# Optimization experiments

Measured on AMD Instinct MI355X. Metric: run time of the kernel, lower is better.

The kernel has to match this reference:

```python
import jax, jax.numpy as jnp
from jax import lax

D_MODEL = 1024
BATCH = 2
SEQ = 16384
DEPTH = 2

GRID_W = 64
RET_HEADS = 4
RET_DK = 128
RET_DV = 128
RET_CHUNK = 128
NA_HEADS = 8
NA_DH = 64
NA_KH = 8
NA_KW = 16
GQA_HEADS = 8
GQA_KV_HEADS = 2
GQA_DH = 64
Q_BLOCK = 128
ROPE_THETA = 10000.0
RMS_EPS = 1e-6
LN_EPS = 1e-5

RET_W = RET_HEADS * RET_DV
NA_W = NA_HEADS * NA_DH
GQA_W = GQA_HEADS * GQA_DH
GQA_KV_W = GQA_KV_HEADS * GQA_DH

IN_SEGMENTS = (
    ("ret_q", RET_HEADS * RET_DK, False),
    ("ret_k", RET_HEADS * RET_DK, False),
    ("ret_v", RET_W, True),
    ("ret_z", RET_W, False),
    ("na_q", NA_W, False),
    ("na_k", NA_W, False),
    ("na_v", NA_W, True),
    ("na_z", NA_W, False),
    ("gqa_q", GQA_W, False),
    ("gqa_k", GQA_KV_W, False),
    ("gqa_v", GQA_KV_W, True),
    ("gqa_z", GQA_W, False),
    ("gate_a", D_MODEL, False),
    ("gate_b", D_MODEL, False),
    ("gate_c", D_MODEL, False),
)


def _dense(key, shape, fan_in, scale=1.0):
    return jax.random.normal(key, shape, jnp.float32) * (scale * fan_in ** -0.5)


def _split_columns(p):
    idx = []
    acc = 0
    for _, size, _ in IN_SEGMENTS[:-1]:
        acc += size
        idx.append(acc)
    return jnp.split(p, idx, axis=-1)


def _layer_norm(x, g, b):
    xf = x.astype(jnp.float32)
    mu = jnp.mean(xf, -1, keepdims=True)
    var = jnp.mean(jnp.square(xf - mu), -1, keepdims=True)
    return ((xf - mu) * lax.rsqrt(var + LN_EPS) * g.astype(jnp.float32) + b.astype(jnp.float32)).astype(x.dtype)


def _rms_norm(x, g):
    xf = x.astype(jnp.float32)
    return (xf * lax.rsqrt(jnp.mean(jnp.square(xf), -1, keepdims=True) + RMS_EPS) * g.astype(jnp.float32)).astype(x.dtype)


def _apply_rope(x, cos, sin):
    half = x.shape[-1] // 2
    x1 = x[..., :half].astype(jnp.float32)
    x2 = x[..., half:].astype(jnp.float32)
    return jnp.concatenate([x1 * cos - x2 * sin, x2 * cos + x1 * sin], -1).astype(x.dtype)


def _retention_bidir(q, k, v, theta_f, theta_b):
    B_, L, H, dk = q.shape
    dv = v.shape[-1]
    C = RET_CHUNK
    N = L // C
    dt = q.dtype
    lf = jax.nn.log_sigmoid(theta_f.astype(jnp.float32))
    lb = jax.nn.log_sigmoid(theta_b.astype(jnp.float32))
    pos = jnp.arange(C, dtype=jnp.float32)
    diff = pos[:, None] - pos[None, :]
    d_intra = jnp.where(diff >= 0,
                        jnp.exp(jnp.maximum(diff, 0.0) * lf[:, None, None]),
                        jnp.exp(jnp.maximum(-diff, 0.0) * lb[:, None, None]))
    w_kf = jnp.exp((C - 1 - pos)[None, :] * lf[:, None])
    w_qf = jnp.exp((pos + 1.0)[None, :] * lf[:, None])
    w_kb = jnp.exp(pos[None, :] * lb[:, None])
    w_qb = jnp.exp((C - pos)[None, :] * lb[:, None])
    chunk_f = jnp.exp(C * lf)[None, :, None, None]
    chunk_b = jnp.exp(C * lb)[None, :, None, None]

    qc = (q * (dk ** -0.5)).reshape(B_, N, C, H, dk)
    kc = k.reshape(B_, N, C, H, dk)
    vc = v.reshape(B_, N, C, H, dv)
    s = jnp.einsum('bnihd,bnjhd->bnhij', qc, kc) * d_intra.astype(dt)
    o = jnp.einsum('bnhij,bnjhe->bnihe', s, vc).astype(jnp.float32)
    kv_f = jnp.einsum('bnjhd,hj,bnjhe->nbhde', kc, w_kf.astype(dt), vc).astype(jnp.float32)
    kv_b = jnp.einsum('bnjhd,hj,bnjhe->nbhde', kc, w_kb.astype(dt), vc).astype(jnp.float32)

    def step_f(S, kv):
        return chunk_f * S + kv, S

    def step_b(R, kv):
        return chunk_b * R + kv, R

    zeros = jnp.zeros((B_, H, dk, dv), jnp.float32)
    _, states_f = lax.scan(step_f, zeros, kv_f)
    _, states_b = lax.scan(step_b, zeros, kv_b, reverse=True)
    qf = qc.astype(jnp.float32)
    o = o + jnp.einsum('bnihd,hi,nbhde->bnihe', qf, w_qf, states_f)
    o = o + jnp.einsum('bnihd,hi,nbhde->bnihe', qf, w_qb, states_b)
    return o.reshape(B_, L, H, dv).astype(dt)


def _neighbourhood_attention(q, k, v, rpb):
    B_, L, H, d = q.shape
    rows = L // GRID_W
    kh = min(NA_KH, rows)
    rows_per_block = Q_BLOCK // GRID_W
    n_blocks = rows // rows_per_block
    qg = (q * (d ** -0.5)).reshape(B_, rows, GRID_W, H, d)
    kg = k.reshape(B_, rows, GRID_W, H, d)
    vg = v.reshape(B_, rows, GRID_W, H, d)
    col = jnp.arange(GRID_W)
    col_start = jnp.clip(col - NA_KW // 2, 0, GRID_W - NA_KW)
    col_in = (col[None, :] >= col_start[:, None]) & (col[None, :] < col_start[:, None] + NA_KW)
    col_idx = jnp.clip(col[None, :] - col[:, None] + NA_KW - 1, 0, 2 * NA_KW - 2)
    mask = col_in[:, None, :]
    neg = jnp.finfo(jnp.float32).min

    def block(i):
        r = i * rows_per_block + jnp.arange(rows_per_block)
        r_start = jnp.clip(r - kh // 2, 0, rows - kh)
        key_rows = r_start[:, None] + jnp.arange(kh)[None, :]
        qb = lax.dynamic_slice_in_dim(qg, i * rows_per_block, rows_per_block, axis=1)
        kb = kg[:, key_rows]
        vb = vg[:, key_rows]
        row_idx = key_rows - r[:, None] + NA_KH - 1
        bias = rpb[:, row_idx][..., col_idx]
        bias = jnp.transpose(bias, (0, 1, 3, 2, 4)).astype(jnp.float32)
        s = jnp.einsum('brqhd,brkwhd->bhrqkw', qb, kb).astype(jnp.float32) + bias[None]
        s = jnp.where(mask, s, neg)
        sh = s.shape
        p = jax.nn.softmax(s.reshape(sh[:-2] + (sh[-2] * sh[-1],)), axis=-1).reshape(sh).astype(v.dtype)
        return jnp.einsum('bhrqkw,brkwhd->brqhd', p, vb)

    o = lax.map(block, jnp.arange(n_blocks))
    return jnp.moveaxis(o, 0, 1).reshape(B_, L, H * d)


def _gqa_attention(q, k, v):
    B_, L, Hq, d = q.shape
    Hkv = k.shape[2]
    G = Hq // Hkv
    qb = (q * (d ** -0.5)).reshape(B_, L // Q_BLOCK, Q_BLOCK, Hkv, G, d)
    qb = jnp.moveaxis(qb, 1, 0)

    def block(qi):
        s = jnp.einsum('bqngd,bknd->bngqk', qi, k).astype(jnp.float32)
        p = jax.nn.softmax(s, axis=-1).astype(v.dtype)
        return jnp.einsum('bngqk,bknd->bqngd', p, v)

    o = lax.map(block, qb)
    return jnp.moveaxis(o, 0, 1).reshape(B_, L, Hq * d)


def _hybrid_layer(x, w_in, theta_f, theta_b, gn_gain, rpb, q_norm, k_norm,
                  w_a, w_b, w_c, w_out, ln_g, ln_b, ret_cs, ax_cs, alpha):
    B_, L, _ = x.shape
    p = jnp.einsum('bld,de->ble', x, w_in)
    (rq, rk, rv, rz, nq, nk, nv, nz, cq, ck, cv, cz, ga, gb, gc) = _split_columns(p)

    rq = _apply_rope(rq.reshape(B_, L, RET_HEADS, RET_DK), *ret_cs)
    rk = _apply_rope(rk.reshape(B_, L, RET_HEADS, RET_DK), *ret_cs)
    ra = _retention_bidir(rq, rk, rv.reshape(B_, L, RET_HEADS, RET_DV), theta_f, theta_b)
    raf = ra.astype(jnp.float32)
    mu = jnp.mean(raf, -1, keepdims=True)
    var = jnp.mean(jnp.square(raf - mu), -1, keepdims=True)
    ra = ((raf - mu) * lax.rsqrt(var + LN_EPS)).reshape(B_, L, RET_W) * gn_gain.astype(jnp.float32)
    o_a = ra.astype(x.dtype) * jax.nn.silu(rz)

    o_b = _neighbourhood_attention(nq.reshape(B_, L, NA_HEADS, NA_DH), nk.reshape(B_, L, NA_HEADS, NA_DH),
                                   nv.reshape(B_, L, NA_HEADS, NA_DH), rpb) * jax.nn.silu(nz)

    cq = _apply_rope(_rms_norm(cq.reshape(B_, L, GQA_HEADS, GQA_DH), q_norm), *ax_cs)
    ck = _apply_rope(_rms_norm(ck.reshape(B_, L, GQA_KV_HEADS, GQA_DH), k_norm), *ax_cs)
    o_c = _gqa_attention(cq, ck, cv.reshape(B_, L, GQA_KV_HEADS, GQA_DH)) * jax.nn.silu(cz)

    y = (jax.nn.sigmoid(ga) * (o_a @ w_a)
         + jax.nn.sigmoid(gb) * (o_b @ w_b)
         + jax.nn.sigmoid(gc) * (o_c @ w_c))
    out = y @ w_out
    return _layer_norm(alpha * x + out, ln_g, ln_b)


def setup_inputs(seed: int = 0) -> dict:
    key = jax.random.key(seed)
    ks = jax.random.split(key, 16)
    beta = (8.0 * DEPTH) ** -0.25
    x = jax.random.normal(ks[0], (BATCH, SEQ, D_MODEL), jnp.float32)
    seg_keys = jax.random.split(ks[1], len(IN_SEGMENTS))
    parts = [_dense(sk, (DEPTH, D_MODEL, size), D_MODEL, beta if is_v else 1.0)
             for sk, (_, size, is_v) in zip(seg_keys, IN_SEGMENTS)]
    w_in = jnp.concatenate(parts, axis=-1)
    eps = 2.0 ** (-5.0 - jnp.arange(RET_HEADS, dtype=jnp.float32))
    theta0 = jnp.log((1.0 - eps) / eps)
    ret_theta_fwd = theta0[None] + 0.1 * jax.random.normal(ks[2], (DEPTH, RET_HEADS), jnp.float32)
    ret_theta_bwd = theta0[None] + 0.1 * jax.random.normal(ks[3], (DEPTH, RET_HEADS), jnp.float32)
    ret_gn_gain = 1.0 + 0.02 * jax.random.normal(ks[4], (DEPTH, RET_W), jnp.float32)
    na_rpb = 0.02 * jax.random.normal(ks[5], (DEPTH, NA_HEADS, 2 * NA_KH - 1, 2 * NA_KW - 1), jnp.float32)
    gqa_q_norm = 1.0 + 0.02 * jax.random.normal(ks[6], (DEPTH, GQA_DH), jnp.float32)
    gqa_k_norm = 1.0 + 0.02 * jax.random.normal(ks[7], (DEPTH, GQA_DH), jnp.float32)
    w_branch_a = _dense(ks[8], (DEPTH, RET_W, D_MODEL), RET_W, beta)
    w_branch_b = _dense(ks[9], (DEPTH, NA_W, D_MODEL), NA_W, beta)
    w_branch_c = _dense(ks[10], (DEPTH, GQA_W, D_MODEL), GQA_W, beta)
    w_out = _dense(ks[11], (DEPTH, D_MODEL, D_MODEL), D_MODEL, beta)
    ln_gain = 1.0 + 0.02 * jax.random.normal(ks[12], (DEPTH, D_MODEL), jnp.float32)
    ln_bias = 0.02 * jax.random.normal(ks[13], (DEPTH, D_MODEL), jnp.float32)
    return {"x": x, "w_in": w_in, "ret_theta_fwd": ret_theta_fwd, "ret_theta_bwd": ret_theta_bwd,
            "ret_gn_gain": ret_gn_gain, "na_rpb": na_rpb, "gqa_q_norm": gqa_q_norm,
            "gqa_k_norm": gqa_k_norm, "w_branch_a": w_branch_a, "w_branch_b": w_branch_b,
            "w_branch_c": w_branch_c, "w_out": w_out, "ln_gain": ln_gain, "ln_bias": ln_bias}


def reference(x, w_in, ret_theta_fwd, ret_theta_bwd, ret_gn_gain, na_rpb, gqa_q_norm,
              gqa_k_norm, w_branch_a, w_branch_b, w_branch_c, w_out, ln_gain, ln_bias):
    L = x.shape[1]
    alpha = (2.0 * DEPTH) ** 0.25
    t = jnp.arange(L)
    tf = t.astype(jnp.float32)
    row = (t // GRID_W).astype(jnp.float32)
    col = (t % GRID_W).astype(jnp.float32)
    inv_ret = 1.0 / (ROPE_THETA ** jnp.linspace(0.0, 1.0, RET_DK // 2, dtype=jnp.float32))
    ang_ret = tf[:, None] * inv_ret[None, :]
    ret_cs = (jnp.cos(ang_ret)[:, None, :], jnp.sin(ang_ret)[:, None, :])
    n_ax = GQA_DH // 4
    inv_ax = ROPE_THETA ** (-jnp.arange(n_ax, dtype=jnp.float32) / n_ax)
    ang_ax = jnp.concatenate([row[:, None] * inv_ax[None, :], col[:, None] * inv_ax[None, :]], -1)
    ax_cs = (jnp.cos(ang_ax)[:, None, :], jnp.sin(ang_ax)[:, None, :])
    for l in range(DEPTH):
        x = _hybrid_layer(x, w_in[l], ret_theta_fwd[l], ret_theta_bwd[l], ret_gn_gain[l], na_rpb[l],
                          gqa_q_norm[l], gqa_k_norm[l], w_branch_a[l], w_branch_b[l], w_branch_c[l],
                          w_out[l], ln_gain[l], ln_bias[l], ret_cs, ax_cs, alpha)
    return x
```

## Files before the change

### kernel.hip

```cpp
#include <hip/hip_runtime.h>
#include <hip/hip_cooperative_groups.h>
#include <cstdio>
#include <cstdint>
namespace pg8 {
#define PG8_LAS __attribute__((address_space(3)))
typedef unsigned short bf16_t;
typedef short bf16x8 __attribute__((ext_vector_type(8)));
typedef float f32x4 __attribute__((ext_vector_type(4)));
typedef unsigned u32x4 __attribute__((ext_vector_type(4)));
constexpr int BM = 256, BK = 64, HALF = 128, HTB = HALF * BK * 2  , STAGE_BYTES = 8 * HTB, NXCD = 8, WGM = 8;

__host__ __device__ __forceinline__ int lds_byte(int r, int c) { const int st = (r >> 4) * 2 + (c >> 5), rr = r & 15, cc = c & 31, ob = rr * 64 + cc * 2; return st * 1024 + (ob ^ (((ob >> 9) & 1) << 5)); }
__host__ __device__ __forceinline__ void stage_rc(int b, int& R, int& C) { const int st = b / 1024, sb = b % 1024, swz = sb ^ (((sb >> 9) & 1) << 5); R = (st >> 1) * 16 + swz / 64; C = (st & 1) * 32 + (swz % 64) / 2; }
__host__ __device__ __forceinline__ int perm32(int rho) { const int n = rho >> 4, i = rho & 15; return 8 * (i >> 2) + 4 * n + (i & 3); }

struct Unit { int pm, pn; };
struct Gemm { const bf16_t* A; const bf16_t* Bt; int M, N, K; };

struct StaticOrder {
    int nM, nN, nwg, G, c;
    __host__ __device__ void init(int M, int N, int G_, int c_) { nM = M / BM; nN = N / BM; nwg = nM * nN; G = G_; c = c_; }
    __host__ __device__ bool next(int i, Unit& u) const {
        const long L = (long)i * G + c; if (L >= nwg) return false;
        int wgid = (int)L; { const int q = nwg / NXCD, r = nwg % NXCD, xcd = wgid % NXCD, off = wgid / NXCD; wgid = (xcd < r ? xcd * (q + 1) : r * (q + 1) + (xcd - r) * q) + off; }
// ... 461 lines not shown
    #undef PK
  }
}

#ifndef ATTN_STORE16
#define ATTN_STORE16(p,v) (*(u32x4*)(p)=(v))
#endif
template<int THRL> __device__ __forceinline__ void attn_unit(int b,int h,int qb,const bf16*Q,const bf16*__restrict__ K,const bf16*__restrict__ V,bf16*O,char*shm,const float Mref){
  int tid=threadIdx.x; asm volatile("":"+v"(tid)); const int lane=tid&63,r32=lane&31,hi=lane>>5; const int wid=__builtin_amdgcn_readfirstlane(tid>>6);
  const long rowbase=(long)b*SEQ; const int q0=qb*QB;
  const bf16*Qw=Q+(rowbase+q0+wid*QBLK)*QP+h*D;
  const bf16*Kh=K+rowbase*KP+(h/GQ)*D,*Vh=V+rowbase*KP+(h/GQ)*D;
  const unsigned lds0=(unsigned)(uintptr_t)shm;
  float*wsf=(float*)(shm+LDS_WS)+wid*64;
  const bf16*ksrc=Kh+(long)lane*KP+wid*8;
  const bf16*vsrc=Vh+(long)(16*(wid&3)+(lane>>2))*KP+(wid>>2)*32+(lane&3)*8;
  const unsigned kdst=lds0+LDS_K+wid*1024, vdst=lds0+LDS_V+wid*1024;
  #define DMA_K(t,slot) glds16(ksrc+(long)(t)*KVBLK*KP,(unsigned)__builtin_amdgcn_readfirstlane(kdst+(slot)))
  #define DMA_V(t,slot) glds16(vsrc+(long)(t)*KVBLK*KP,(unsigned)__builtin_amdgcn_readfirstlane(vdst+(slot)))
  const int vb0=(int)(lds0+LDS_V)+((lane>>4)&1)*32+(lane&3)*8+(4*hi+((lane&15)>>2))*64;
  const char*Kbase=shm+LDS_K; bf16x8 kf[8];
  const lds_cptr shm3=(lds_cptr)shm; const lds_cptr kp0=shm3+LDS_K+hi*1024+r32*16; const lds_cptr vp0=shm3+LDS_V+((lane>>4)&1)*32+(lane&3)*8+(4*hi+((lane&15)>>2))*64;
  const int NT=SEQ/KVBLK;
  DMA_K(0,0);DMA_V(0,0);DMA_K(1,SLOTB);
  bf16x8 qr[4];
  #pragma unroll
  for(int d0=0;d0<4;++d0)qr[d0]=*reinterpret_cast<const bf16x8*>(&Qw[(long)r32*QP+d0*16+hi*8]);
  float mhat=0.f,l_reg=0.f;f32x16 o[2];o[0]=f32x16{};o[1]=f32x16{};f32x16 negm=f32x16{};asm volatile("":"+v"(negm));
  #define CMASK(P0,P1,t) do{}while(0)
  bool resc=false;
  #define START(P0,P1) do{ const float rm=Mref; resc=false; \
    { const float dl=rm; mhat=fadd_s(mhat,dl); \
      _Pragma("unroll") for(int r=0;r<16;++r){P0[r]=fsub_s(P0[r],dl);P1[r]=fsub_s(P1[r],dl);} \
      _Pragma("unroll") for(int r=0;r<16;++r)negm[r]=-mhat; asm volatile("":"+v"(negm)); } \
    _Pragma("unroll") for(int r=0;r<16;++r)P0[r]=__builtin_amdgcn_exp2f(P0[r]); }while(0)
  #define RESC() do{}while(0)
  f32x16 pA0,pA1,pB0,pB1;
  int sl_prev=0,sl_cur=0,sl_next=SLOTB;
  #define ROT() do{sl_prev=sl_cur;sl_cur=sl_next;sl_next=(sl_next==(NSLOT-1)*SLOTB)?0:sl_next+SLOTB;}while(0)
  DMA_K(2,2*SLOTB);
  WAIT_BAR(3);
  qkt(pA0,pA1,Kbase,qr,negm,r32,hi);asm volatile("s_nop 15\n\ts_nop 7":"+v"(pA0),"+v"(pA1));CMASK(pA0,pA1,0);
  START(pA0,pA1);
  _Pragma("unroll") for(int r=0;r<16;++r)pA1[r]=__builtin_amdgcn_exp2f(pA1[r]);
  WAIT_BAR(0);
  DMA_K(3,0);DMA_V(1,SLOTB);
  ROT();
  kload8(kf,kp0+sl_cur);
  WAIT_BAR(2);
  s16x4 vlo[8],vhi[8]; u32x4 pw0,pw1,pw2,pw3;
  #define PKW(P,B) cvtpk_s(P[B],P[B+1])
  #define PAF(k) __builtin_bit_cast(bf16x8,pw##k)
  #define VFR(i) (bf16x8){vlo[i][0],vlo[i][1],vlo[i][2],vlo[i][3],vhi[i][0],vhi[i][1],vhi[i][2],vhi[i][3]}
  #define PIN(x) asm volatile("":"+v"(x))
  #define GAPA(MF,A0,A1,A2,A3,W0,W1,PW) do{ MF; sacc+=A0; sacc+=A1; sacc+=A2; sacc+=A3; PIN(sacc); W0; W1; PIN(PW); SBAR(); }while(0)
  #define EX(v) __builtin_amdgcn_exp2f(v)
  #define GAPB(MF,X,B) do{ MF; X[B]=EX(X[B]); X[B+1]=EX(X[B+1]); X[B+2]=EX(X[B+2]); X[B+3]=EX(X[B+3]); PIN(X); SBAR(); }while(0)
  #define VRD(i) do{ vlo[i]=vtr(vp_+(((i)>>2)*4096+((i)&3)*1024)); vhi[i]=vtr(vp_+(((i)>>2)*4096+((i)&3)*1024+512)); }while(0)
  #define KRD(G,j) do{ if(G){ kload2(kf,kp0+sl_next,j); SBAR(); } }while(0)
  #define STEP(C0,C1,P0,P1,t,GK,GV,GL) do{ SBAR(); \
    const lds_cptr vp_=vp0+sl_prev; \
    VRD(0); SBAR(); float sacc=(P0[0]+P0[1]); \
    GAPA(C0=__builtin_amdgcn_mfma_f32_32x32x16_bf16(kf[0],qr[0],negm,0,0,0), P0[2],P0[3],P0[4],P0[5],     pw0[0]=PKW(P0,0), pw0[1]=PKW(P0,2), pw0); \
    VRD(4); SBAR(); GAPA(C1=__builtin_amdgcn_mfma_f32_32x32x16_bf16(kf[1],qr[0],negm,0,0,0), P0[6],P0[7],P0[8],P0[9],     pw0[2]=PKW(P0,4), pw0[3]=PKW(P0,6), pw0); \
    VRD(1); SBAR(); GAPA(C0=__builtin_amdgcn_mfma_f32_32x32x16_bf16(kf[2],qr[1],C0,0,0,0),   P0[10],P0[11],P0[12],P0[13], pw1[0]=PKW(P0,8), pw1[1]=PKW(P0,10), pw1); \
    VRD(5); SBAR(); GAPA(C1=__builtin_amdgcn_mfma_f32_32x32x16_bf16(kf[3],qr[1],C1,0,0,0),   P0[14],P0[15],P1[0],P1[1],   pw1[2]=PKW(P0,12),pw1[3]=PKW(P0,14), pw1); \
    VRD(2); SBAR(); GAPA(C0=__builtin_amdgcn_mfma_f32_32x32x16_bf16(kf[4],qr[2],C0,0,0,0),   P1[2],P1[3],P1[4],P1[5],     pw2[0]=PKW(P1,0), pw2[1]=PKW(P1,2), pw2); \
    VRD(6); SBAR(); GAPA(C1=__builtin_amdgcn_mfma_f32_32x32x16_bf16(kf[5],qr[2],C1,0,0,0),   P1[6],P1[7],P1[8],P1[9],     pw2[2]=PKW(P1,4), pw2[3]=PKW(P1,6), pw2); \
    VRD(3); SBAR(); GAPA(C0=__builtin_amdgcn_mfma_f32_32x32x16_bf16(kf[6],qr[3],C0,0,0,0),   P1[10],P1[11],P1[12],P1[13], pw3[0]=PKW(P1,8), pw3[1]=PKW(P1,10), pw3); \
    VRD(7); SBAR(); GAPA(C1=__builtin_amdgcn_mfma_f32_32x32x16_bf16(kf[7],qr[3],C1,0,0,0),   P1[14],P1[15],0.f,0.f,       pw3[2]=PKW(P1,12),pw3[3]=PKW(P1,14), pw3); \
    l_reg+=sacc; \
    if(GK){DMA_K((t)+3,sl_cur);} if(GV){DMA_V((t)+1,sl_next);} \
    CMASK(C0,C1,t); \
    SBAR(); \
    GAPB(o[0]=__builtin_amdgcn_mfma_f32_32x32x16_bf16(PAF(0),VFR(0),o[0],0,0,0), C0,0); \
    GAPB(o[1]=__builtin_amdgcn_mfma_f32_32x32x16_bf16(PAF(0),VFR(4),o[1],0,0,0), C0,4); \
    KRD(GL,0); GAPB(o[0]=__builtin_amdgcn_mfma_f32_32x32x16_bf16(PAF(1),VFR(1),o[0],0,0,0), C0,8); \
    KRD(GL,1); GAPB(o[1]=__builtin_amdgcn_mfma_f32_32x32x16_bf16(PAF(1),VFR(5),o[1],0,0,0), C0,12); \
    KRD(GL,2); GAPB(o[0]=__builtin_amdgcn_mfma_f32_32x32x16_bf16(PAF(2),VFR(2),o[0],0,0,0), C1,0); \
    KRD(GL,3); GAPB(o[1]=__builtin_amdgcn_mfma_f32_32x32x16_bf16(PAF(2),VFR(6),o[1],0,0,0), C1,4); \
    GAPB(o[0]=__builtin_amdgcn_mfma_f32_32x32x16_bf16(PAF(3),VFR(3),o[0],0,0,0), C1,8); \
    GAPB(o[1]=__builtin_amdgcn_mfma_f32_32x32x16_bf16(PAF(3),VFR(7),o[1],0,0,0), C1,12); \
    }while(0)
  if(wid>=4)__builtin_amdgcn_s_setprio(1);
  int t=1;
  #undef CMASK
  #define CMASK(P0,P1,t) do{}while(0)
  for(;t+5<NT;t+=2){
    STEP(pB0,pB1,pA0,pA1,t,true,true,true);     WAIT_BAR(2); RESC(); ROT();
    STEP(pA0,pA1,pB0,pB1,t+1,true,true,true);   WAIT_BAR(2); RESC(); ROT();
  }
  #undef CMASK
  #define CMASK(P0,P1,t) do{}while(0)
  #define ENDW(tt) do{ if((tt)+3<NT){WAIT_BAR(2);} else if((tt)+2<NT){WAIT_BAR(1);} else {WAIT_BAR(0);} }while(0)
  for(;t+1<NT;t+=2){
    STEP(pB0,pB1,pA0,pA1,t,(t+3<NT),(t+1<NT),(t+1<NT));       ENDW(t);   RESC(); ROT();
    STEP(pA0,pA1,pB0,pB1,t+1,(t+4<NT),(t+2<NT),(t+2<NT));     ENDW(t+1); RESC(); ROT();
  }
  STEP(pB0,pB1,pA0,pA1,NT-1,false,false,false); RESC();
  { float sacc=pB0[0]+pB0[1]; _Pragma("unroll") for(int r=2;r<16;++r)sacc+=pB0[r]; _Pragma("unroll") for(int r=0;r<16;++r)sacc+=pB1[r]; l_reg+=sacc;
    pw0=(u32x4){PKW(pB0,0),PKW(pB0,2),PKW(pB0,4),PKW(pB0,6)};pw1=(u32x4){PKW(pB0,8),PKW(pB0,10),PKW(pB0,12),PKW(pB0,14)};pw2=(u32x4){PKW(pB1,0),PKW(pB1,2),PKW(pB1,4),PKW(pB1,6)};pw3=(u32x4){PKW(pB1,8),PKW(pB1,10),PKW(pB1,12),PKW(pB1,14)};
    SBAR(); pv(o,vb0+sl_cur,PAF(0),PAF(1),PAF(2),PAF(3)); }
  #undef PKW
  #undef PAF
  #undef VFR
  #undef PIN
  #undef GAPA
  #undef GAPB
  #undef EX
  #undef VRD
  #undef KRD
  #undef STEP
  #undef ENDW
  __builtin_amdgcn_s_setprio(0);
  {auto rr=__builtin_amdgcn_permlane32_swap(__float_as_uint(l_reg),__float_as_uint(l_reg),false,false);l_reg=__uint_as_float(rr[0])+__uint_as_float(rr[1]);}
  if(hi==0)wsf[32+r32]=l_reg;asm volatile("s_waitcnt lgkmcnt(0)":::"memory");
  float rli[16];
  #pragma unroll
  for(int r=0;r<16;++r)rli[r]=__builtin_amdgcn_rcpf(wsf[32+crow(r,hi)]);
  bf16*Ow=O+(rowbase+q0+wid*QBLK)*QP+h*D;
  { bf16*stg=(bf16*)(shm+LDS_OST)+wid*2048;
    #pragma unroll
    for(int r=0;r<16;++r){const int orow=crow(r,hi);
      #pragma unroll
      for(int d0=0;d0<2;++d0)stg[orow*64+d0*32+r32]=__float2bfloat16(o[d0][r]*rli[r]);}
    asm volatile("s_waitcnt lgkmcnt(0)":::"memory");
    #pragma unroll
    for(int i=0;i<4;++i){const int row=i*8+(lane>>3),ch=lane&7; const u32x4 v=*(const u32x4*)(stg+row*64+ch*8); ATTN_STORE16(Ow+(long)row*QP+ch*8,v);} }
  asm volatile("s_waitcnt lgkmcnt(0)\n\ts_barrier":::"memory");
  #undef DMA_K
  #undef DMA_V
  #undef CMASK
  #undef START
  #undef RESC
  #undef ROT
}
constexpr int ATTN_LDS_BYTES=LDS_BYTES;
struct AttnTensors { const bf16* Q; const bf16* K; const bf16* V; bf16* O; };
template<int THRL=8> __device__ __forceinline__ void attn_phase(char*lds,const AttnTensors&T,int vcu,int G,const float Mref){
  constexpr int NU=BATCH*NHEAD*NQB; const bool packed=(G*4==NU);
  for(int i=0;;++i){ const int u=packed?((i<4)?vcu*4+i:NU):(vcu+i*G); if(u>=NU)break; const int bh=u/NQB, qb=u%NQB; attn_unit<THRL>(bh/NHEAD,bh%NHEAD,qb,T.Q,T.K,T.V,T.O,lds,Mref); }
}
#undef SBAR
#undef WAIT_BAR
}
namespace mix {
typedef unsigned short bf16_t;
typedef short bf16x8 __attribute__((ext_vector_type(8)));
typedef float f32x4 __attribute__((ext_vector_type(4)));
typedef unsigned u32x4 __attribute__((ext_vector_type(4)));
constexpr int L = 16384;
#define RLAS __attribute__((address_space(3)))
#define MFMA16(a, b, c) __builtin_amdgcn_mfma_f32_16x16x32_bf16(a, b, c, 0, 0, 0)
__device__ __forceinline__ unsigned pk(float lo, float hi) { return pg8::cvt_pk_bf16(lo, hi); }
__device__ __forceinline__ bf16x8 ld8(const bf16_t* p) { return *(const bf16x8*)p; }
__device__ __forceinline__ bf16x8 pack8(float a0, float a1, float a2, float a3, float a4, float a5, float a6, float a7) {
    u32x4 w; w.x = pk(a0, a1); w.y = pk(a2, a3); w.z = pk(a4, a5); w.w = pk(a6, a7); return __builtin_bit_cast(bf16x8, w); }
__device__ __forceinline__ bf16_t bf1(float f) { return (bf16_t)(pk(f, 0.f) & 0xffffu); }
__device__ __forceinline__ float log2_sigmoid(float th) { return -log1pf(expf(-th)) * 1.4426950408889634f; }

__device__ __forceinline__ void ret_kv_block(int cu, int tid, RLAS unsigned char* lds, const bf16_t* RKT, const bf16_t* RVT, bf16_t* ST, const float* thf, const float* thb) {
    const int b = cu >> 9, h = (cu >> 7) & 3, n = cu & 127; const int lane = tid & 63, w = tid >> 6, g = lane >> 4, c16 = lane & 15, eb = w & 3, dh = w >> 2;
    const float l2f = log2_sigmoid(thf[h]), l2b = log2_sigmoid(thb[h]);
    {
        bf16x8 kq[4], vq[4];
#pragma unroll
        for (int i = 0; i < 4; ++i) { const int p = tid + 512 * i, row = p >> 4, cc = p & 15; const size_t src = ((size_t)((b * 4 + h) * 128 + row)) * L + n * 128 + cc * 8;
            kq[i] = ld8(RKT + src); vq[i] = ld8(RVT + src); }
#pragma unroll
        for (int i = 0; i < 4; ++i) { const int p = tid + 512 * i, row = p >> 4, cc = p & 15;
            *(RLAS bf16x8*)(lds + row * 256 + ((cc ^ (row & 15)) << 4)) = kq[i];
            *(RLAS bf16x8*)(lds + 32768 + row * 256 + ((cc ^ (row & 15)) << 4)) = vq[i]; }
    }
    __syncthreads();
    f32x4 aF[2][4], aB[2][4];
#pragma unroll
    for (int et = 0; et < 2; ++et)
#pragma unroll
        for (int dt = 0; dt < 4; ++dt) { aF[et][dt] = (f32x4){0.f, 0.f, 0.f, 0.f}; aB[et][dt] = (f32x4){0.f, 0.f, 0.f, 0.f}; }
#pragma unroll
    for (int ks = 0; ks < 4; ++ks) {
        float wf[8], wb[8];
#pragma unroll
        for (int jj = 0; jj < 8; ++jj) { const int j = ks * 32 + 8 * g + jj; wf[jj] = __builtin_amdgcn_exp2f((float)(127 - j) * l2f); wb[jj] = __builtin_amdgcn_exp2f((float)j * l2b); }
        bf16x8 Af[2], Ab[2];
#pragma unroll
        for (int et = 0; et < 2; ++et) { const int row = eb * 32 + et * 16 + c16;
            const u32x4 v = __builtin_bit_cast(u32x4, *(const RLAS bf16x8*)(lds + 32768 + row * 256 + (((ks * 4 + g) ^ (row & 15)) << 4)));
            float x[8] = {pg8::bf_lo(v.x), pg8::bf_hi(v.x), pg8::bf_lo(v.y), pg8::bf_hi(v.y), pg8::bf_lo(v.z), pg8::bf_hi(v.z), pg8::bf_lo(v.w), pg8::bf_hi(v.w)};
            Af[et] = pack8(x[0] * wf[0], x[1] * wf[1], x[2] * wf[2], x[3] * wf[3], x[4] * wf[4], x[5] * wf[5], x[6] * wf[6], x[7] * wf[7]);
            Ab[et] = pack8(x[0] * wb[0], x[1] * wb[1], x[2] * wb[2], x[3] * wb[3], x[4] * wb[4], x[5] * wb[5], x[6] * wb[6], x[7] * wb[7]); }
#pragma unroll
        for (int dt = 0; dt < 4; ++dt) { const int row = dh * 64 + dt * 16 + c16; const bf16x8 bk = *(const RLAS bf16x8*)(lds + row * 256 + (((ks * 4 + g) ^ (row & 15)) << 4));
#pragma unroll
            for (int et = 0; et < 2; ++et) { aF[et][dt] = MFMA16(bk, Af[et], aF[et][dt]); aB[et][dt] = MFMA16(bk, Ab[et], aB[et][dt]); } }
    }
    bf16_t* SF = ST + ((size_t)(((0 * 2 + b) * 4 + h) * 128 + n)) * 16384; bf16_t* SB = ST + ((size_t)(((1 * 2 + b) * 4 + h) * 128 + n)) * 16384;
// ... 113 lines not shown
    {
        const int th = c16 >> 3, kkey = (c16 & 3) | (((c16 >> 2) & 1) << 2);
        unsigned kb_[2][2];
#pragma unroll
        for (int tt = 0; tt < 2; ++tt) { const int o = (8 * (c16 >> 2) + 4 * tt + (c16 & 3)) & 15; const int rowl = (dr + 4 * th) * 64 + cb + o;
            kb_[tt][0] = (unsigned)(rowl * 128 + (((0 + g) ^ kkey) << 4)); kb_[tt][1] = (unsigned)(rowl * 128 + (((4 + g) ^ kkey) << 4)); }
#pragma unroll
        for (int kk = 0; kk < 4; ++kk)
#pragma unroll
            for (int ct = 0; ct < 3; ++ct)
#pragma unroll
                for (int tt = 0; tt < 2; ++tt) { const int imm = (kk * 64 + 16 * ct) * 128;
                    f32x4 a = (f32x4){0.f, 0.f, 0.f, 0.f};
                    a = MFMA16(*(const RLAS bf16x8*)(lds + kb_[tt][0] + imm), qf[0], a);
                    a = MFMA16(*(const RLAS bf16x8*)(lds + kb_[tt][1] + imm), qf[1], a); S[3 * kk + ct][tt] = a; }
    }
    const int c = g4 * 16 + c16, cs = min(max(c - 8, 0), 48);
    const RLAS float* rp = (const RLAS float*)(lds + NA_LDS_RPB);
    float mx = -3.0e38f;
    {
        const int krow0 = rs + 4 * (g >> 1) - r + 7, kcl = cb + 8 * (g & 1) - c + 15;
#pragma unroll
        for (int kk = 0; kk < 4; ++kk)
#pragma unroll
            for (int ct = 0; ct < 3; ++ct)
#pragma unroll
                for (int tt = 0; tt < 2; ++tt)
#pragma unroll
                    for (int i = 0; i < 4; ++i) { const int dc = kcl + 16 * ct + 4 * tt + i;
                        const int kc = dc + c - 15; const bool valid = (kc >= cs) && (kc < cs + 16);
                        const int ci = min(max(dc, 0), 30);
                        const float sv = valid ? S[3 * kk + ct][tt][i] + rp[(krow0 + kk) * 31 + ci] : -3.0e38f; S[3 * kk + ct][tt][i] = sv; mx = fmaxf(mx, sv); }
    }
    mx = fmaxf(mx, __shfl_xor(mx, 16)); mx = fmaxf(mx, __shfl_xor(mx, 32));
    float sum = 0.f;
#pragma unroll
    for (int gi = 0; gi < 12; ++gi)
#pragma unroll
        for (int tt = 0; tt < 2; ++tt)
#pragma unroll
            for (int i = 0; i < 4; ++i) { const float pv = __builtin_amdgcn_exp2f((S[gi][tt][i] - mx) * 1.4426950408889634f); S[gi][tt][i] = pv; sum += pv; }
    sum += __shfl_xor(sum, 16); sum += __shfl_xor(sum, 32);
    f32x4 O[4];
#pragma unroll
    for (int et = 0; et < 4; ++et) O[et] = (f32x4){0.f, 0.f, 0.f, 0.f};
    {
        const int vkey = (c16 >> 1) & 7; unsigned vb_[3];
#pragma unroll
        for (int ct = 0; ct < 3; ++ct) { const int low3 = (cb >> 3) + 2 * ct + (g & 1); vb_[ct] = (unsigned)(NA_LDS_V + c16 * 1152 + (((dr + 4 * (g >> 1)) * 8 + (low3 ^ vkey)) << 4)); }
#pragma unroll
        for (int kk = 0; kk < 4; ++kk)
#pragma unroll
            for (int ct = 0; ct < 3; ++ct) { const int gi = 3 * kk + ct;
                const bf16x8 pf = pack8(S[gi][0][0], S[gi][0][1], S[gi][0][2], S[gi][0][3], S[gi][1][0], S[gi][1][1], S[gi][1][2], S[gi][1][3]);
#pragma unroll
                for (int et = 0; et < 4; ++et) O[et] = MFMA16(pf, *(const RLAS bf16x8*)(lds + vb_[ct] + kk * 128 + et * 18432), O[et]); }
    }
    const float rinv = 1.0f / sum;
#pragma unroll
    for (int i = 0; i < 4; ++i) { const float ri = __shfl(rinv, 4 * g + i); bf16_t* op = OB + (qtok + 4 * g + i) * 512 + h * 64 + c16;
#pragma unroll
        for (int et = 0; et < 4; ++et) op[et * 16] = bf1(O[et][i] * ri); }
    __syncthreads();
}
#undef MFMA16
}

namespace cg = cooperative_groups;
#define LAS __attribute__((address_space(3)))
#define GAS __attribute__((address_space(1)))
typedef unsigned short bf16;
typedef unsigned v4u __attribute__((ext_vector_type(4)));
typedef float f32x4 __attribute__((ext_vector_type(4)));
constexpr int NWAVES = 8;
constexpr int BATCH = 2, SEQ = 16384, T = BATCH * SEQ, D = 1024, DEPTH = 2, DIN = 8448, N1 = 3840, N3 = 4608;
constexpr float LN_EPS = 1e-5f;
constexpr size_t SZ_WL = (size_t)(DIN + 1536 + 1024) * 1024 * 2;
constexpr size_t WO_IN = 0, WO_A = (size_t)DIN * 1024, WO_B = WO_A + 1024 * 512, WO_C = WO_B + 1024 * 512, WO_OUT = WO_C + 1024 * 512;
constexpr size_t SZ_H = (size_t)T * 512 * 2;
constexpr size_t WS_W = 0, WS_XB = WS_W + DEPTH * SZ_WL, WS_OA = WS_XB + (size_t)T * D * 2, WS_OB = WS_OA + SZ_H, WS_OC = WS_OB + SZ_H,
                 WS_RK = WS_OC + SZ_H, WS_RKT = WS_RK + SZ_H, WS_RVT = WS_RKT + SZ_H, WS_NK = WS_RVT + SZ_H, WS_NVT = WS_NK + SZ_H,
                 WS_CK = WS_NVT + SZ_H, WS_CV = WS_CK + (size_t)T * 128 * 2, WS_ST = WS_CV + (size_t)T * 128 * 2, WS_END = WS_ST + (size_t)2 * 2 * 4 * 128 * 16384 * 4;
constexpr size_t WS_BAR = WS_END;
constexpr size_t WS_ZERO_BYTES = 256 + 2 * 128 * 256, WS_XCH = WS_BAR + WS_ZERO_BYTES, WS_TOP = WS_XCH + (size_t)32768 * 4 * 8;
constexpr size_t WS_SG = WS_RK, WS_Y = WS_SG + (size_t)T * 3072 * 2;
static_assert(WS_TOP <= (size_t)512 * 1024 * 1024 && WS_END % 256 == 0 && WS_Y + (size_t)T * 1024 * 2 <= WS_END && WS_XB % 256 == 0, "d_ws map");
constexpr int LDS_BYTES = 151552;
static_assert(mix::NA_LDS_END <= LDS_BYTES, "LDS map");

__device__ __forceinline__ int in_src_col(int n) {
    if (n < N1) { const int pn = n >> 8, w = n & 255, bj = w >> 7, wcc = (w >> 5) & 3;
        if (pn < 4) { const int base = (pn < 2) ? 0 : 512, head = 2 * (pn & 1) + (wcc >> 1); return base + head * 128 + bj * 64 + 32 * (wcc & 1); }
        if (pn < 6) return 1024 + 256 * (pn - 4) + w;
        if (pn < 8) return 3072 + 256 * (pn - 6) + w;
        if (pn < 10) return 2048 + 256 * (pn - 8) + w;
        if (pn < 12) return 2560 + 256 * (pn - 10) + w;
        if (pn < 14) { const int head = 4 * (pn - 12) + wcc; return 4096 + head * 64 + bj * 32; }
        if (wcc < 2) return 4608 + wcc * 64 + bj * 32;
        return 4736 + 64 * bj + 32 * (wcc - 2);
    }
    const int c = n - N1;
    if (c < 512) return 1536 + c; if (c < 1024) return 3584 + (c - 512); if (c < 1536) return 4864 + (c - 1024); return 5376 + (c - 1536);
}
__device__ __forceinline__ unsigned f2bf(float f) { unsigned u = __builtin_bit_cast(unsigned, f); return (u + 0x7fffu + ((u >> 16) & 1u)) >> 16; }
__device__ __forceinline__ unsigned pk2(float lo, float hi) { return f2bf(lo) | (f2bf(hi) << 16); }
#define LDS_WAIT() asm volatile("s_waitcnt lgkmcnt(0)" ::: "memory")
__device__ __forceinline__ void transpose_item(const float* W, int K, int N, bf16* WT, bool smap, LAS float* scr, int item, int lane) {
    const int nblk = N / 32, kb = item / nblk, nb = item % nblk, k0 = 64 * kb, n0 = 32 * nb; const int sc0 = smap ? in_src_col(n0) : n0;
#pragma unroll 8
    for (int i = 0; i < 32; ++i) { const int kk = 2 * i + (lane >> 5); scr[kk * 33 + (lane & 31)] = W[(size_t)(k0 + kk) * N + sc0 + (lane & 31)]; }
    LDS_WAIT(); asm volatile("" ::: "memory");
    const int c = lane & 7;
#pragma unroll
    for (int j = 0; j < 4; ++j) { const int n = (lane >> 3) + 8 * j; const LAS float* s = scr + (8 * c) * 33 + n;
        v4u o; o.x = pk2(s[0 * 33], s[1 * 33]); o.y = pk2(s[2 * 33], s[3 * 33]); o.z = pk2(s[4 * 33], s[5 * 33]); o.w = pk2(s[6 * 33], s[7 * 33]);
        *(v4u*)(WT + (size_t)(n0 + n) * K + k0 + 8 * c) = o; }
    LDS_WAIT(); asm volatile("" ::: "memory");
}
__device__ __forceinline__ float wave_sum(float v) {
#pragma unroll
    for (int o = 1; o < 64; o <<= 1) v += __shfl_xor(v, o);
    return v;
}

struct Args { const float* in[14]; float* out; unsigned char* ws; };
typedef const __attribute__((address_space(4))) unsigned long long* kargp_t;
__device__ __forceinline__ kargp_t kargs() { kargp_t p = (kargp_t)__builtin_amdgcn_kernarg_segment_ptr(); asm volatile("" : "+s"(p)); return p; }
#define ARG_IN(i) ((const float*)(const GAS float*)kargs()[i])
#define ARG_OUT ((float*)(GAS float*)kargs()[14])
#define ARG_WS ((unsigned char*)(GAS unsigned char*)kargs()[15])
#define BF(w, off) ((bf16*)((w) + (off)))
__global__ void __launch_bounds__(NWAVES * 64, 2) fwd(Args args) {
    extern __shared__ __attribute__((aligned(16))) unsigned char lds[];
    cg::grid_group grid = cg::this_grid();
#define PHASE_IDS() int tid = threadIdx.x; asm volatile("" : "+v"(tid)); const int lane = tid & 63, wave = __builtin_amdgcn_readfirstlane(tid >> 6); \
    int G = gridDim.x; asm volatile("" : "+s"(G)); int bx = blockIdx.x; asm volatile("" : "+s"(bx)); \
    const int vcu = (G % 8 == 0) ? (bx % 8) * (G / 8) + bx / 8 : bx; const int gw = vcu * NWAVES + wave, NGW = G * NWAVES; (void)lane; (void)gw; (void)NGW; (void)vcu
    LAS unsigned char* ldsl = (LAS unsigned char*)lds;
    int nbar = 0;
    grid.sync();
#define GRID_SYNC() do { asm volatile("s_waitcnt vmcnt(0) lgkmcnt(0)" ::: "memory"); __syncthreads(); ++nbar; \
        if (threadIdx.x == 0) { unsigned* bw = (unsigned*)(ARG_WS + WS_BAR); __builtin_amdgcn_fence(__ATOMIC_RELEASE, "agent"); asm volatile("s_waitcnt vmcnt(0)" ::: "memory"); \
            __hip_atomic_fetch_add(bw, 1u, __ATOMIC_RELAXED, __HIP_MEMORY_SCOPE_AGENT); const unsigned want = (unsigned)nbar * gridDim.x; \
            while (__hip_atomic_load(bw, __ATOMIC_RELAXED, __HIP_MEMORY_SCOPE_AGENT) < want) __builtin_amdgcn_s_sleep(1); \
            __builtin_amdgcn_fence(__ATOMIC_ACQUIRE, "agent"); asm volatile("s_waitcnt vmcnt(0)" ::: "memory"); } \
        __syncthreads(); } while (0)
    {
        PHASE_IDS(); unsigned char* w = ARG_WS;
        LAS float* scr = (LAS float*)(ldsl + wave * 16384);
        constexpr int I_IN = (1024 / 64) * (DIN / 32), I_BR = (512 / 64) * (1024 / 32), I_OUT = (1024 / 64) * (1024 / 32), I_L = I_IN + 3 * I_BR + I_OUT;
        for (int it = gw; it < DEPTH * I_L; it += NGW) {
            const int l = it / I_L; int r = it % I_L; bf16* WL = BF(w, WS_W + (size_t)l * SZ_WL);
            if (r < I_IN) { transpose_item(ARG_IN(1) + (size_t)l * 1024 * DIN, 1024, DIN, WL + WO_IN, true, scr, r, lane); continue; } r -= I_IN;
            if (r < I_BR) { transpose_item(ARG_IN(8) + (size_t)l * 512 * 1024, 512, 1024, WL + WO_A, false, scr, r, lane); continue; } r -= I_BR;
            if (r < I_BR) { transpose_item(ARG_IN(9) + (size_t)l * 512 * 1024, 512, 1024, WL + WO_B, false, scr, r, lane); continue; } r -= I_BR;
            if (r < I_BR) { transpose_item(ARG_IN(10) + (size_t)l * 512 * 1024, 512, 1024, WL + WO_C, false, scr, r, lane); continue; } r -= I_BR;
            transpose_item(ARG_IN(11) + (size_t)l * 1024 * 1024, 1024, 1024, WL + WO_OUT, false, scr, r, lane);
        }
        const float* x_in = ARG_IN(0); bf16* XB = BF(w, WS_XB);
        for (int m0 = gw; m0 < T; m0 += 4 * NGW) {
            f32x4 v[4][4];
#pragma unroll
            for (int q = 0; q < 4; ++q) { const f32x4* xr = (const f32x4*)(x_in + (size_t)(m0 + q * NGW) * D) + lane;
#pragma unroll
                for (int j = 0; j < 4; ++j) v[q][j] = xr[64 * j]; }
#pragma unroll
            for (int q = 0; q < 4; ++q) { unsigned long long* o8 = (unsigned long long*)(XB + (size_t)(m0 + q * NGW) * D) + lane;
#pragma unroll
                for (int j = 0; j < 4; ++j) o8[64 * j] = (unsigned long long)pk2(v[q][j][0], v[q][j][1]) | ((unsigned long long)pk2(v[q][j][2], v[q][j][3]) << 32); } }
    }
    GRID_SYNC();

#pragma unroll 1
    for (int l = 0; l < DEPTH; ++l) {
        { PHASE_IDS(); unsigned char* w = ARG_WS; const bf16* WL = BF(w, WS_W + (size_t)l * SZ_WL);
          pg8::Gemm g{BF(w, WS_XB), WL + WO_IN, T, N1, D}; pg8::StaticOrder S; S.init(T, N1, G, bx);
          pg8::EpiIn E{BF(w, WS_OA), BF(w, WS_OB), BF(w, WS_OC), BF(w, WS_RK), BF(w, WS_RKT), BF(w, WS_RVT), BF(w, WS_NK), BF(w, WS_NVT), BF(w, WS_CK), BF(w, WS_CV), ARG_IN(6) + l * 64, ARG_IN(7) + l * 64};
          pg8::gemm_phase<pg8::EpiIn, pg8::StaticOrder, true, true>(ldsl, g, S, E);
          }
        GRID_SYNC();
        { PHASE_IDS(); unsigned char* w = ARG_WS; const float* thf = ARG_IN(2) + l * 4; const float* thb = ARG_IN(3) + l * 4;
          for (int cu = vcu; cu < 1024; cu += G) mix::ret_kv_block(cu, tid, ldsl, BF(w, WS_RKT), BF(w, WS_RVT), BF(w, WS_ST), thf, thb);
          }
        GRID_SYNC();
        { PHASE_IDS(); unsigned char* w = ARG_WS; const float* thf = ARG_IN(2) + l * 4; const float* thb = ARG_IN(3) + l * 4; unsigned* ST2 = (unsigned*)(w + WS_ST);
          for (int e = bx * (NWAVES * 64) + tid; e < 16 * 8192; e += G * NWAVES * 64) {
            const int stream = e >> 13, ed2 = e & 8191, dir = stream >> 3, h = stream & 3;
            const float cdec = __builtin_amdgcn_exp2f(128.0f * mix::log2_sigmoid(dir ? thb[h] : thf[h]));
            unsigned* base = ST2 + (size_t)stream * 128 * 8192 + ed2; float s0 = 0.f, s1 = 0.f;
#pragma unroll 1
            for (int nb = 0; nb < 128; nb += 32) {
                unsigned kv[32];
#pragma unroll
                for (int j = 0; j < 32; ++j) { const int n = dir ? 127 - (nb + j) : nb + j; kv[j] = base[(size_t)n * 8192]; }
#pragma unroll
                for (int j = 0; j < 32; ++j) { const int n = dir ? 127 - (nb + j) : nb + j; base[(size_t)n * 8192] = pk2(s0, s1); s0 = cdec * s0 + __uint_as_float(kv[j] << 16); s1 = cdec * s1 + __uint_as_float(kv[j] & 0xffff0000u); }
            }
          } }
        GRID_SYNC();
        { PHASE_IDS(); unsigned char* w = ARG_WS;
          const attn_body::AttnTensors AT{(const attn_body::bf16*)BF(w, WS_OC), (const attn_body::bf16*)BF(w, WS_CK), (const attn_body::bf16*)BF(w, WS_CV), (attn_body::bf16*)BF(w, WS_OC)};
          float gq = fabsf(ARG_IN(6)[l * 64 + lane]), gk = fabsf(ARG_IN(7)[l * 64 + lane]);
#pragma unroll
          for (int o = 1; o < 64; o <<= 1) { gq = fmaxf(gq, __shfl_xor(gq, o)); gk = fmaxf(gk, __shfl_xor(gk, o)); }
          const float Mref = fminf(8.0f * 1.4426950408889634f * gq * gk, 100.0f);
          attn_body::attn_phase<8>((char*)lds, AT, vcu, G, Mref); }
        { PHASE_IDS(); unsigned char* w = ARG_WS; const float* rpb = ARG_IN(5) + l * 8 * 15 * 31;
          for (int cu = vcu; cu < 2048; cu += G) mix::na_block(cu, tid, ldsl, BF(w, WS_OB), BF(w, WS_NK), BF(w, WS_NVT), rpb);
          }
        { PHASE_IDS(); unsigned char* w = ARG_WS; const float* thf = ARG_IN(2) + l * 4; const float* thb = ARG_IN(3) + l * 4; const float* gain = ARG_IN(4) + l * 512;
          for (int cu = vcu; cu < 1024; cu += G) mix::ret_out_block(cu, tid, ldsl, BF(w, WS_OA), BF(w, WS_RK), BF(w, WS_RVT), BF(w, WS_ST), thf, thb, gain);
          }
        GRID_SYNC();
        { PHASE_IDS(); unsigned char* w = ARG_WS; const bf16* WL = BF(w, WS_W + (size_t)l * SZ_WL);
          pg8::Gemm g{BF(w, WS_XB), WL + WO_IN + (size_t)N1 * 1024, T, 1536, D}; pg8::StaticOrder S; S.init(T, 1536, G, bx);
          pg8::EpiZ E{BF(w, WS_OA)};
          pg8::gemm_phase<pg8::EpiZ, pg8::StaticOrder, true, true>(ldsl, g, S, E); }
        { PHASE_IDS(); unsigned char* w = ARG_WS; const bf16* WL = BF(w, WS_W + (size_t)l * SZ_WL);
          pg8::Gemm g{BF(w, WS_XB), WL + WO_IN + (size_t)(N1 + 1536) * 1024, T, 3072, D}; pg8::StaticOrder S; S.init(T, 3072, G, bx);
          pg8::EpiG E{BF(w, WS_SG)};
          pg8::gemm_phase<pg8::EpiG, pg8::StaticOrder, true, true>(ldsl, g, S, E);
          }
        GRID_SYNC();
        {
            PHASE_IDS(); unsigned char* w = ARG_WS; const bf16* WL = BF(w, WS_W + (size_t)l * SZ_WL);
            pg8::Gemm g{BF(w, WS_OA), WL + WO_A, 3 * T, 3 * D, 512}; pg8::BranchOrder S{G, bx};
            pg8::EpiBr E{BF(w, WS_SG), BF(w, WS_Y)};
            pg8::gemm_phase<pg8::EpiBr, pg8::BranchOrder, true, true>(ldsl, g, S, E);
        }
// ... 33 lines not shown
```

Measured before the change: 4.740 ms.

## Replace flat grid barrier with hierarchical per-XCD barrier and drop wave priority boost

Replaces the single global atomic-counter grid barrier with a two-level barrier. Workgroups first arrive on a per-XCD counter, and only the last arriver on each XCD touches a shared top-level counter and generation word. Per-XCD membership is counted once at startup and cached in LDS, and spins carry a timeout escape. This is meant to cut cross-die atomic contention on the many phase barriers, at the cost of more complex synchronisation code. Separately, it removes the s_setprio boost for the upper waves in the attention loop.

Measured after the change: 4.595 ms. -3.0%, faster.

```diff
diff --git a/kernel.hip b/kernel.hip
--- a/kernel.hip
+++ b/kernel.hip
@@ -567,7 +567,6 @@
     GAPB(o[0]=__builtin_amdgcn_mfma_f32_32x32x16_bf16(PAF(3),VFR(3),o[0],0,0,0), C1,8); \
     GAPB(o[1]=__builtin_amdgcn_mfma_f32_32x32x16_bf16(PAF(3),VFR(7),o[1],0,0,0), C1,12); \
     }while(0)
-  if(wid>=4)__builtin_amdgcn_s_setprio(1);
   int t=1;
   #undef CMASK
   #define CMASK(P0,P1,t) do{}while(0)
@@ -597,7 +596,6 @@
   #undef KRD
   #undef STEP
   #undef ENDW
-  __builtin_amdgcn_s_setprio(0);
   {auto rr=__builtin_amdgcn_permlane32_swap(__float_as_uint(l_reg),__float_as_uint(l_reg),false,false);l_reg=__uint_as_float(rr[0])+__uint_as_float(rr[1]);}
   if(hi==0)wsf[32+r32]=l_reg;asm volatile("s_waitcnt lgkmcnt(0)":::"memory");
   float rli[16];
@@ -877,7 +875,9 @@
                  WS_RK = WS_OC + SZ_H, WS_RKT = WS_RK + SZ_H, WS_RVT = WS_RKT + SZ_H, WS_NK = WS_RVT + SZ_H, WS_NVT = WS_NK + SZ_H,
                  WS_CK = WS_NVT + SZ_H, WS_CV = WS_CK + (size_t)T * 128 * 2, WS_ST = WS_CV + (size_t)T * 128 * 2, WS_END = WS_ST + (size_t)2 * 2 * 4 * 128 * 16384 * 4;
 constexpr size_t WS_BAR = WS_END;
-constexpr size_t WS_ZERO_BYTES = 256 + 2 * 128 * 256, WS_XCH = WS_BAR + WS_ZERO_BYTES, WS_TOP = WS_XCH + (size_t)32768 * 4 * 8;
+constexpr size_t WS_XBAR = 256 + 2 * 128 * 256, WS_ZERO_BYTES = WS_XBAR + 14080, WS_XCH = WS_BAR + WS_ZERO_BYTES;
+static_assert(WS_ZERO_BYTES % 256 == 0, "barrier words");
+constexpr size_t WS_TOP = WS_XCH + (size_t)32768 * 4 * 8;
 constexpr size_t WS_SG = WS_RK, WS_Y = WS_SG + (size_t)T * 3072 * 2;
 static_assert(WS_TOP <= (size_t)512 * 1024 * 1024 && WS_END % 256 == 0 && WS_Y + (size_t)T * 1024 * 2 <= WS_END && WS_XB % 256 == 0, "d_ws map");
 constexpr int LDS_BYTES = 151552;
@@ -916,6 +916,74 @@
 #pragma unroll
     for (int o = 1; o < 64; o <<= 1) v += __shfl_xor(v, o);
     return v;
+}
+
+#define XB_TMO      128
+#define XB_XCNT(j)  (256  + 64 * (j))
+#define XB_XSUB(j)  (1280 + 64 * (j))
+#define XB_XGEN(j)  (2304 + 64 * (j))
+#define XB_TOP      3328
+#define XB_TOPGEN   3392
+#define XCD_BAR_WORDS 3456
+#define XB_SPIN_CAP (1u << 18)
+
+__device__ __forceinline__ unsigned xb_ld(unsigned* p)              { return __hip_atomic_load(p, __ATOMIC_RELAXED, __HIP_MEMORY_SCOPE_AGENT); }
+__device__ __forceinline__ unsigned xb_add(unsigned* p, unsigned v) { return __hip_atomic_fetch_add(p, v, __ATOMIC_RELAXED, __HIP_MEMORY_SCOPE_AGENT); }
+__device__ __forceinline__ unsigned xb_xcc_id() { return (unsigned)__builtin_amdgcn_s_getreg((3 << 11) | 20) & 0xFu; }
+#define XB_SPIN(cond, bar) do { unsigned _sp = 0; while (cond) { __builtin_amdgcn_s_sleep(1); \
+    if ((++_sp & 255u) == 0u) { if (xb_ld(&(bar)[XB_TMO])) break; if (_sp > XB_SPIN_CAP) { atomicAdd(&(bar)[XB_TMO], 1u); break; } } } } while (0)
+
+struct XcdBarrier {
+    unsigned* bar; unsigned x;
+    volatile LAS unsigned* st;
+};
+
+__device__ __forceinline__ XcdBarrier xcd_barrier_post(unsigned* bar, volatile LAS unsigned* st) {
+    XcdBarrier b; b.bar = bar; b.x = xb_xcc_id(); b.st = st;
+    if (threadIdx.x == 0) (void)xb_add(&bar[XB_XCNT(b.x)], 1u);
+    return b;
+}
+__device__ __forceinline__ void xcd_barrier_complete(unsigned* bar, unsigned x, unsigned& nloc, unsigned& nx) {
+    const unsigned G = gridDim.x * gridDim.y * gridDim.z;
+    unsigned sum, cnt, mine, sp = 0u;
+    for (;;) {
+        sum = 0u; cnt = 0u; mine = 0u;
+#pragma unroll
+        for (unsigned j = 0; j < 16; ++j) { const unsigned c = xb_ld(&bar[XB_XCNT(j)]); sum += c; cnt += (c > 0u) ? 1u : 0u; mine = (j == x) ? c : mine; }
+        if (sum == G) break;
+        __builtin_amdgcn_s_sleep(1);
+        if ((++sp & 255u) == 0u) { if (xb_ld(&bar[XB_TMO])) break; if (sp > XB_SPIN_CAP) { atomicAdd(&bar[XB_TMO], 1u); break; } }
+    }
+    nloc = mine > 0u ? mine : 1u; nx = cnt > 0u ? cnt : 1u;
+}
+
+__device__ __forceinline__ void xcd_barrier(const XcdBarrier& b) {
+    asm volatile("s_waitcnt vmcnt(0)" ::: "memory");
+    __syncthreads();
+    if (threadIdx.x == 0) {
+        unsigned* bar = b.bar;
+        __builtin_amdgcn_s_waitcnt(0);
+        unsigned nloc = b.st[0], nx = b.st[1];
+        if (nloc == 0u) { xcd_barrier_complete(bar, b.x, nloc, nx); b.st[0] = nloc; b.st[1] = nx; }
+        const unsigned old = xb_add(&bar[XB_XSUB(b.x)], 1u);
+        const unsigned gen = old / nloc;
+        if (old + 1u == (gen + 1u) * nloc) {
+            __builtin_amdgcn_fence(__ATOMIC_RELEASE, "agent");
+            asm volatile("s_waitcnt vmcnt(0)" ::: "memory");
+            const unsigned og = xb_add(&bar[XB_TOP], 1u);
+            const unsigned tg = og / nx;
+            if (og + 1u == (tg + 1u) * nx) xb_add(&bar[XB_TOPGEN], 1u);
+            else XB_SPIN(xb_ld(&bar[XB_TOPGEN]) == tg, bar);
+            __builtin_amdgcn_fence(__ATOMIC_ACQUIRE, "agent");
+            xb_add(&bar[XB_XGEN(b.x)], 1u);
+            asm volatile("s_waitcnt vmcnt(0)" ::: "memory");
+        } else {
+            XB_SPIN(xb_ld(&bar[XB_XGEN(b.x)]) == gen, bar);
+            __builtin_amdgcn_fence(__ATOMIC_ACQUIRE, "agent");
+            asm volatile("s_waitcnt vmcnt(0)" ::: "memory");
+        }
+    }
+    __syncthreads();
 }
 
 struct Args { const float* in[14]; float* out; unsigned char* ws; };
@@ -932,14 +1000,12 @@
     int G = gridDim.x; asm volatile("" : "+s"(G)); int bx = blockIdx.x; asm volatile("" : "+s"(bx)); \
     const int vcu = (G % 8 == 0) ? (bx % 8) * (G / 8) + bx / 8 : bx; const int gw = vcu * NWAVES + wave, NGW = G * NWAVES; (void)lane; (void)gw; (void)NGW; (void)vcu
     LAS unsigned char* ldsl = (LAS unsigned char*)lds;
-    int nbar = 0;
+    volatile LAS unsigned* xst = (volatile LAS unsigned*)(uintptr_t)151040;
+    if (threadIdx.x < 2) xst[threadIdx.x] = 0u;
+    __syncthreads();
+    { XcdBarrier b0 = xcd_barrier_post((unsigned*)(ARG_WS + WS_BAR + WS_XBAR), xst); (void)b0; }
     grid.sync();
-#define GRID_SYNC() do { asm volatile("s_waitcnt vmcnt(0) lgkmcnt(0)" ::: "memory"); __syncthreads(); ++nbar; \
-        if (threadIdx.x == 0) { unsigned* bw = (unsigned*)(ARG_WS + WS_BAR); __builtin_amdgcn_fence(__ATOMIC_RELEASE, "agent"); asm volatile("s_waitcnt vmcnt(0)" ::: "memory"); \
-            __hip_atomic_fetch_add(bw, 1u, __ATOMIC_RELAXED, __HIP_MEMORY_SCOPE_AGENT); const unsigned want = (unsigned)nbar * gridDim.x; \
-            while (__hip_atomic_load(bw, __ATOMIC_RELAXED, __HIP_MEMORY_SCOPE_AGENT) < want) __builtin_amdgcn_s_sleep(1); \
-            __builtin_amdgcn_fence(__ATOMIC_ACQUIRE, "agent"); asm volatile("s_waitcnt vmcnt(0)" ::: "memory"); } \
-        __syncthreads(); } while (0)
+#define GRID_SYNC() do { XcdBarrier xb_; xb_.bar = (unsigned*)(ARG_WS + WS_BAR + WS_XBAR); xb_.x = xb_xcc_id(); xb_.st = xst; xcd_barrier(xb_); } while (0)
     {
         PHASE_IDS(); unsigned char* w = ARG_WS;
         LAS float* scr = (LAS float*)(ldsl + wave * 16384);
```
